# Performance work log

Measured on AMD Instinct MI355X. Metric: run time of the kernel, lower is better.

## Reference

```python
"""Bidirectional hybrid encoder trunk: DEPTH post-norm (DeepNorm) layers.

Each layer:
  z = x @ w_in  (single combined input projection, columns partitioned into
      [attention q | k | v | RG-LRU input | RG-LRU gelu gate | merge gate attn | merge gate rnn])
  branch A: banded-block sliding-window GQA (|i-j| <= 128) with partial rotary
            (first quarter of head dims, theta 5e5) and a learned per-head sink logit
  branch B: bidirectional RG-LRU (Griffin recurrent block): per-direction short
            width-4 depthwise conv (causal forward / anti-causal backward) and
            per-direction RG-LRU, directions summed, times gelu gate branch
  merge   : m = sigmoid(g_a) * (A @ w_proj_attn) + sigmoid(g_r) * (B @ w_proj_rnn)
  x <- LN(alpha * x + m @ w_out)
  channel mixer: GeGLU MLP with centred width-3 depthwise conv on the gate branch
  per-layer embedding: sigmoid(x @ w_ple_gate) * (p[i] @ w_ple)
  x <- LN(alpha * x + ffn(x) + ple)

Inputs: x (BATCH, SEQ, D_MODEL), p (DEPTH, BATCH, SEQ, 256), weights stacked over DEPTH.
Output: (BATCH, SEQ, D_MODEL).
"""
import jax, jax.numpy as jnp
from jax import lax
import numpy as np

D_MODEL = 1024
BATCH = 8
SEQ = 2048
DEPTH = 4

N_HEADS = 8
N_KV_HEADS = 2
HEAD_DIM = 128
Q_GROUP = N_HEADS // N_KV_HEADS
WINDOW = 128
BLOCK = 128
ROPE_THETA = 500000.0
ROPE_DIM = HEAD_DIM // 4
D_RNN = D_MODEL
N_RNN_BLOCKS = 4
RNN_BLOCK_W = D_RNN // N_RNN_BLOCKS
RNN_CONV_W = 4
RG_C = 8.0
D_FF = 3 * D_MODEL
FFN_CONV_W = 3
D_PLE = 256
LN_EPS = 1e-5
DN_ALPHA = (2 * DEPTH) ** 0.25
DN_BETA = (8 * DEPTH) ** -0.25

Q_WIDTH = N_HEADS * HEAD_DIM
KV_WIDTH = N_KV_HEADS * HEAD_DIM
IN_SIZES = (Q_WIDTH, KV_WIDTH, KV_WIDTH, D_RNN, D_RNN, D_MODEL, D_MODEL)
D_IN = sum(IN_SIZES)


def layer_norm(x, g, b):
    xf = x.astype(jnp.float32)
    mu = jnp.mean(xf, axis=-1, keepdims=True)
    var = jnp.mean(jnp.square(xf - mu), axis=-1, keepdims=True)
    y = (xf - mu) * lax.rsqrt(var + LN_EPS) * g.astype(jnp.float32) + b.astype(jnp.float32)
    return y.astype(x.dtype)


def rope_tables(seq_len, dtype):
    pos = jnp.arange(seq_len, dtype=jnp.float32)
    inv = ROPE_THETA ** (-jnp.arange(0, ROPE_DIM, 2, dtype=jnp.float32) / ROPE_DIM)
    ang = pos[:, None] * inv[None, :]
    return jnp.cos(ang).astype(dtype), jnp.sin(ang).astype(dtype)


def partial_rope(x, cos, sin):
    half = ROPE_DIM // 2
    x1, x2, rest = x[..., :half], x[..., half:ROPE_DIM], x[..., ROPE_DIM:]
    c = cos[None, :, None, :]
    s = sin[None, :, None, :]
    return jnp.concatenate([x1 * c - x2 * s, x2 * c + x1 * s, rest], axis=-1)


def band_blocks(t):
    bsz, s = t.shape[:2]
    nb = s // BLOCK
    tp = jnp.pad(t, ((0, 0), (BLOCK, BLOCK), (0, 0), (0, 0)))
    tb = tp.reshape(bsz, nb + 2, BLOCK, *t.shape[2:])
    return jnp.concatenate([tb[:, :-2], tb[:, 1:-1], tb[:, 2:]], axis=2)


def local_attention(q, k, v, sink):
    bsz, s = q.shape[:2]
    nb = s // BLOCK
    qb = q.reshape(bsz, nb, BLOCK, N_KV_HEADS, Q_GROUP, HEAD_DIM)
    kb = band_blocks(k)
    vb = band_blocks(v)
    logits = jnp.einsum('bnqhgd,bnkhd->bnhgqk', qb, kb,
                        preferred_element_type=jnp.float32) * (HEAD_DIM ** -0.5)
    qi = jnp.arange(BLOCK)[:, None]
    kj = jnp.arange(3 * BLOCK)[None, :]
    band = jnp.abs(kj - BLOCK - qi) <= WINDOW
    kpos = jnp.arange(nb)[:, None] * BLOCK - BLOCK + jnp.arange(3 * BLOCK)[None, :]
    in_range = (kpos >= 0) & (kpos < s)
    valid = band[None] & in_range[:, None, :]
    logits = jnp.where(valid[None, :, None, None], logits, -1e30)
    sink_col = jnp.broadcast_to(
        sink.astype(jnp.float32).reshape(1, 1, N_KV_HEADS, Q_GROUP, 1, 1),
        logits.shape[:-1] + (1,))
    probs = jax.nn.softmax(jnp.concatenate([logits, sink_col], axis=-1), axis=-1)[..., :-1]
    out = jnp.einsum('bnhgqk,bnkhd->bnqhgd', probs.astype(v.dtype), vb)
    return out.reshape(bsz, s, Q_WIDTH)


def directional_conv(x, w, b, reverse):
    kw = w.shape[0]
    s = x.shape[1]
    if reverse:
        xp = jnp.pad(x, ((0, 0), (0, kw - 1), (0, 0)))
        y = sum(w[k] * xp[:, k:k + s] for k in range(kw))
    else:
        xp = jnp.pad(x, ((0, 0), (kw - 1, 0), (0, 0)))
        y = sum(w[k] * xp[:, kw - 1 - k:kw - 1 - k + s] for k in range(kw))
    return y + b


def centred_conv(x, w, b):
    kw = w.shape[0]
    s = x.shape[1]
    pad = (kw - 1) // 2
    xp = jnp.pad(x, ((0, 0), (pad, pad), (0, 0)))
    return sum(w[k] * xp[:, k:k + s] for k in range(kw)) + b


def rg_lru(x, w_a, b_a, w_x, b_x, lam, reverse):
    bsz, s, c = x.shape
    xb = x.reshape(bsz, s, N_RNN_BLOCKS, RNN_BLOCK_W)
    gate_a = jax.nn.sigmoid(jnp.einsum('bsnc,ncd->bsnd', xb, w_a).reshape(bsz, s, c) + b_a)
    gate_x = jax.nn.sigmoid(jnp.einsum('bsnc,ncd->bsnd', xb, w_x).reshape(bsz, s, c) + b_x)
    log_a = -RG_C * gate_a.astype(jnp.float32) * jax.nn.softplus(-lam.astype(jnp.float32))
    a = jnp.exp(log_a)
    mult = jnp.sqrt(-jnp.expm1(2.0 * log_a))
    start = jnp.arange(s) == (s - 1 if reverse else 0)
    mult = jnp.where(start[None, :, None], 1.0, mult)
    u = x.astype(jnp.float32) * gate_x.astype(jnp.float32) * mult

    def combine(left, right):
        a_l, b_l = left
        a_r, b_r = right
        return a_l * a_r, a_r * b_l + b_r

    _, h = lax.associative_scan(combine, (a, u), reverse=reverse, axis=1)
    return h.astype(x.dtype)


def setup_inputs(seed: int = 0) -> dict:
    key = jax.random.key(seed)
    ks = jax.random.split(key, 32)
    f32 = jnp.float32
    L = DEPTH

    def nrm(k, shape, scale):
        return jax.random.normal(k, shape, f32) * scale

    rad = jax.random.uniform(ks[10], (L, 2, D_RNN), f32, 0.9, 0.999)
    return {
        "x": jax.random.normal(ks[0], (BATCH, SEQ, D_MODEL), f32),
        "p": jax.random.normal(ks[1], (DEPTH, BATCH, SEQ, D_PLE), f32),
        "ln_in_g": 1.0 + nrm(ks[2], (D_MODEL,), 0.02),
        "ln_in_b": nrm(ks[3], (D_MODEL,), 0.02),
        "w_in": nrm(ks[4], (L, D_MODEL, D_IN), D_MODEL ** -0.5),
        "attn_sink": nrm(ks[5], (L, N_HEADS), 0.5),
        "rnn_conv_w": nrm(ks[6], (L, 2, RNN_CONV_W, D_RNN), RNN_CONV_W ** -0.5),
        "rnn_conv_b": nrm(ks[7], (L, 2, D_RNN), 0.02),
        "rg_w_a": nrm(ks[8], (L, 2, N_RNN_BLOCKS, RNN_BLOCK_W, RNN_BLOCK_W), RNN_BLOCK_W ** -0.5),
        "rg_b_a": nrm(ks[9], (L, 2, D_RNN), 0.02),
        "rg_w_x": nrm(ks[11], (L, 2, N_RNN_BLOCKS, RNN_BLOCK_W, RNN_BLOCK_W), RNN_BLOCK_W ** -0.5),
        "rg_b_x": nrm(ks[12], (L, 2, D_RNN), 0.02),
        "rg_lambda": jnp.log(rad) - jnp.log1p(-rad),
        "w_proj_attn": nrm(ks[13], (L, Q_WIDTH, D_MODEL), Q_WIDTH ** -0.5),
        "w_proj_rnn": nrm(ks[14], (L, D_RNN, D_MODEL), D_RNN ** -0.5),
        "w_out": nrm(ks[15], (L, D_MODEL, D_MODEL), DN_BETA * D_MODEL ** -0.5),
        "ln1_g": 1.0 + nrm(ks[16], (L, D_MODEL), 0.02),
        "ln1_b": nrm(ks[17], (L, D_MODEL), 0.02),
        "w_up": nrm(ks[18], (L, D_MODEL, 2 * D_FF), D_MODEL ** -0.5),
        "ffn_conv_w": nrm(ks[19], (L, FFN_CONV_W, D_FF), FFN_CONV_W ** -0.5),
        "ffn_conv_b": nrm(ks[20], (L, D_FF), 0.02),
        "w_down": nrm(ks[21], (L, D_FF, D_MODEL), DN_BETA * D_FF ** -0.5),
        "w_ple": nrm(ks[22], (L, D_PLE, D_MODEL), DN_BETA * D_PLE ** -0.5),
        "w_ple_gate": nrm(ks[23], (L, D_MODEL, D_MODEL), D_MODEL ** -0.5),
        "ln2_g": 1.0 + nrm(ks[24], (L, D_MODEL), 0.02),
        "ln2_b": nrm(ks[25], (L, D_MODEL), 0.02),
    }


def reference(x, p, ln_in_g, ln_in_b, w_in, attn_sink, rnn_conv_w, rnn_conv_b,
              rg_w_a, rg_b_a, rg_w_x, rg_b_x, rg_lambda, w_proj_attn, w_proj_rnn,
              w_out, ln1_g, ln1_b, w_up, ffn_conv_w, ffn_conv_b, w_down,
              w_ple, w_ple_gate, ln2_g, ln2_b):
    bsz, s, _ = x.shape
    cos, sin = rope_tables(s, x.dtype)
    split_points = np.cumsum(IN_SIZES)[:-1].tolist()
    h = layer_norm(x, ln_in_g, ln_in_b)
    for i in range(DEPTH):
        z = h @ w_in[i]
        q, k, v, xr, yr, ga, gr = jnp.split(z, split_points, axis=-1)
        q = partial_rope(q.reshape(bsz, s, N_HEADS, HEAD_DIM), cos, sin)
        k = partial_rope(k.reshape(bsz, s, N_KV_HEADS, HEAD_DIM), cos, sin)
        v = v.reshape(bsz, s, N_KV_HEADS, HEAD_DIM)
        attn = local_attention(q, k, v, attn_sink[i])

        xf = directional_conv(xr, rnn_conv_w[i, 0], rnn_conv_b[i, 0], False)
        xb = directional_conv(xr, rnn_conv_w[i, 1], rnn_conv_b[i, 1], True)
        hr = (rg_lru(xf, rg_w_a[i, 0], rg_b_a[i, 0], rg_w_x[i, 0], rg_b_x[i, 0], rg_lambda[i, 0], False)
              + rg_lru(xb, rg_w_a[i, 1], rg_b_a[i, 1], rg_w_x[i, 1], rg_b_x[i, 1], rg_lambda[i, 1], True))
        rnn = hr * jax.nn.gelu(yr)

        merged = (jax.nn.sigmoid(ga) * (attn @ w_proj_attn[i])
                  + jax.nn.sigmoid(gr) * (rnn @ w_proj_rnn[i]))
        h = layer_norm(DN_ALPHA * h + merged @ w_out[i], ln1_g[i], ln1_b[i])

        gate, val = jnp.split(h @ w_up[i], 2, axis=-1)
        gate = centred_conv(gate, ffn_conv_w[i], ffn_conv_b[i])
        ffn = (jax.nn.gelu(gate) * val) @ w_down[i]
        ple = jax.nn.sigmoid(h @ w_ple_gate[i]) * (p[i] @ w_ple[i])
        h = layer_norm(DN_ALPHA * h + ffn + ple, ln2_g[i], ln2_b[i])
    return h
```

## Files before the change

kernel.hip:

```cpp
#include <hip/hip_runtime.h>
#include <hip/hip_cooperative_groups.h>
#include <cstdio>
#include <cstdint>
namespace cg = cooperative_groups;

#define LAS __attribute__((address_space(3)))
#define DI __device__ __forceinline__
typedef unsigned short bf16;
typedef short bf16x8 __attribute__((ext_vector_type(8)));
typedef float f32x4 __attribute__((ext_vector_type(4)));
typedef float f32x16 __attribute__((ext_vector_type(16)));
typedef unsigned u32x4 __attribute__((ext_vector_type(4)));
typedef unsigned u32x2 __attribute__((ext_vector_type(2)));
typedef __bf16 bf16x2_t __attribute__((ext_vector_type(2)));
typedef float f32x2_t __attribute__((ext_vector_type(2)));

constexpr int BATCH = 8, SEQ = 2048, D = 1024, DEPTH = 4, M = BATCH * SEQ;
constexpr int NH = 8, NKV = 2, HD = 128, DIN = 5632, DFF = 3072, DPLE = 256;
constexpr float LN_EPS = 1e-5f;
constexpr float DN_ALPHA = 1.6817928305074290f;
constexpr float LOG2E = 1.4426950408889634f;
constexpr float QSCALE = 0.08838834764831845f * LOG2E;

constexpr size_t MiB = 1u << 20;
constexpr size_t WS_ROPE = 0;
constexpr size_t WS_BAR = 512 * 1024;
constexpr size_t WS_W = 1 * MiB;
constexpr size_t W_IN = 0, W_G = W_IN + (size_t)DIN * D, W_PA = W_G + 8 * 512 * 256, W_PR = W_PA + (size_t)D * D, W_O = W_PR + (size_t)D * 2 * D,
                 W_UP = W_O + (size_t)D * D, W_DN = W_UP + (size_t)2 * DFF * D, W_PLE = W_DN + (size_t)D * DFF, W_PG = W_PLE + (size_t)D * DPLE, W_END = W_PG + (size_t)D * D;
static_assert(W_END * 2 <= 42 * MiB, "weights");
constexpr size_t WS_PB = WS_W + 42 * MiB;
constexpr size_t WS_HB = WS_PB + 8 * MiB;
constexpr size_t WS_Z = WS_HB + 32 * MiB;
constexpr size_t WS_ATT = WS_Z + 176 * MiB;
constexpr size_t WS_XFB = WS_ATT + 32 * MiB;
constexpr size_t WS_EXTRA = WS_XFB + 64 * MiB;
constexpr size_t WS_END = WS_EXTRA + 64 * MiB;
static_assert(WS_END <= 440 * MiB, "ws");
constexpr size_t Z_Q = 0, Z_K = (size_t)M * 1024, Z_V = (size_t)M * 1280, Z_XR = (size_t)M * 1536, Z_GY = (size_t)M * 2560, Z_SA = (size_t)M * 3584, Z_SR = (size_t)M * 4608;

constexpr int LDS_BYTES = 135168;

DI unsigned pk2(float lo, float hi) { f32x2_t v = {lo, hi}; bf16x2_t b = __builtin_convertvector(v, bf16x2_t); return __builtin_bit_cast(unsigned, b); }
DI float bflo(unsigned u) { return __uint_as_float(u << 16); }
DI float bfhi(unsigned u) { return __uint_as_float(u & 0xffff0000u); }
DI float sigm(float x) { return __builtin_amdgcn_rcpf(1.f + __builtin_amdgcn_exp2f(-LOG2E * x)); }
DI float gelu_t(float x) { const float u = 0.7978845608028654f * (x + 0.044715f * x * x * x); return x * sigm(2.f * u); }
DI void unpack8(const u32x4 w, float (&v)[8]) { v[0] = bflo(w.x); v[1] = bfhi(w.x); v[2] = bflo(w.y); v[3] = bfhi(w.y); v[4] = bflo(w.z); v[5] = bfhi(w.z); v[6] = bflo(w.w); v[7] = bfhi(w.w); }
DI u32x4 pack8(const float (&v)[8]) { u32x4 w; w.x = pk2(v[0], v[1]); w.y = pk2(v[2], v[3]); w.z = pk2(v[4], v[5]); w.w = pk2(v[6], v[7]); return w; }
DI float shx(float v, int mask, int lane) { return __int_as_float(__builtin_amdgcn_ds_bpermute((lane ^ mask) << 2, __float_as_int(v))); }
DI float wave_sum(float v, int lane) {
#pragma unroll
    for (int o = 1; o < 64; o <<= 1) v += shx(v, o, lane);
    return v;
}
DI int get_tid(int wid_s) { int l; asm volatile("v_mbcnt_lo_u32_b32 %0, -1, 0\n\tv_mbcnt_hi_u32_b32 %0, -1, %0" : "=v"(l)); return wid_s * 64 + l; }
#define LDS_WAIT() asm volatile("s_waitcnt lgkmcnt(0)" ::: "memory")

namespace pg8 {
constexpr int BM = 256, BK = 64, HALF = 128, HTB = HALF * BK * 2, NXCD = 8, WGM = 8;
DI int lds_byte(int r, int c) { const int st = (r >> 4) * 2 + (c >> 5), rr = r & 15, cc = c & 31, ob = rr * 64 + cc * 2; return st * 1024 + (ob ^ (((ob >> 9) & 1) << 5)); }
DI void stage_rc(int b, int& R, int& C) { const int st = b / 1024, sb = b % 1024, swz = sb ^ (((sb >> 9) & 1) << 5); R = (st >> 1) * 16 + swz / 64; C = (st & 1) * 32 + (swz % 64) / 2; }
DI int perm32(int rho) { const int n = rho >> 4, i = rho & 15; return 8 * (i >> 2) + 4 * n + (i & 3); }
struct Unit { int pm, pn, g; };

struct TileOrder {
    int nM, nN, nwg, G, c; const char* Ab; const char* Bb; size_t atile, btile;
    DI void init(int Mr, int N, int G_, int c_, const void* A, int lda, const void* Bt, int K) { nM = Mr / BM; nN = N / BM; nwg = nM * nN; G = G_; c = c_; Ab = (const char*)A; Bb = (const char*)Bt; atile = (size_t)BM * lda * 2; btile = (size_t)BM * K * 2; }
    DI bool next(int i, Unit& u) const {
        const int L = i * G + c; if (L >= nwg) return false;
        int wgid = L; { const int q = nwg / NXCD, r = nwg % NXCD, xcd = wgid % NXCD, off = wgid / NXCD; wgid = (xcd < r ? xcd * (q + 1) : r * (q + 1) + (xcd - r) * q) + off; }
        const int nig = WGM * nN, gid = wgid / nig, fm = gid * WGM, gsz = (nM - fm) < WGM ? (nM - fm) : WGM;
        u.pm = fm + ((wgid % nig) % gsz); u.pn = (wgid % nig) / gsz; u.g = 0; return true;
    }
// ... 179 lines not shown
    bf16* O;
    DI void operator()(EPI_ARGS) const {
        EPI_FOR_ROWS {
            const int row = EPI_ROW;
#pragma unroll
            for (int bj = 0; bj < 2; ++bj) {
                const int col = u.pn * 256 + bj * 128 + wc * 32 + 8 * fq;
                float v[8] = EPI_V8(bj);
                if constexpr (MODE == EP_UP) { *(u32x4*)(O + (size_t)row * (2 * DFF) + col) = pack8(v); }
                else {
                    const size_t off = (size_t)row * 1024 + col;
                    if constexpr (MODE == EP_PA) { float s[8]; unpack8(*(const u32x4*)(S + off), s);
                        *(f32x4*)(F + off) = (f32x4){v[0] * s[0], v[1] * s[1], v[2] * s[2], v[3] * s[3]}; *(f32x4*)(F + off + 4) = (f32x4){v[4] * s[4], v[5] * s[5], v[6] * s[6], v[7] * s[7]}; }
                    if constexpr (MODE == EP_PR) { float s[8]; unpack8(*(const u32x4*)(S + off), s); const f32x4 t0 = *(const f32x4*)(F + off), t1 = *(const f32x4*)(F + off + 4);
                        float r[8] = {t0[0] + v[0] * s[0], t0[1] + v[1] * s[1], t0[2] + v[2] * s[2], t0[3] + v[3] * s[3], t1[0] + v[4] * s[4], t1[1] + v[5] * s[5], t1[2] + v[6] * s[6], t1[3] + v[7] * s[7]};
                        *(u32x4*)(O + off) = pack8(r); }
                    if constexpr (MODE == EP_OUT) { const f32x4 t0 = *(const f32x4*)(F + off), t1 = *(const f32x4*)(F + off + 4);
                        *(f32x4*)(F + off) = (f32x4){DN_ALPHA * t0[0] + v[0], DN_ALPHA * t0[1] + v[1], DN_ALPHA * t0[2] + v[2], DN_ALPHA * t0[3] + v[3]};
                        *(f32x4*)(F + off + 4) = (f32x4){DN_ALPHA * t1[0] + v[4], DN_ALPHA * t1[1] + v[5], DN_ALPHA * t1[2] + v[6], DN_ALPHA * t1[3] + v[7]}; }
                    if constexpr (MODE == EP_PLE1) { *(f32x4*)(F + off) = (f32x4){v[0], v[1], v[2], v[3]}; *(f32x4*)(F + off + 4) = (f32x4){v[4], v[5], v[6], v[7]}; }
                    if constexpr (MODE == EP_PLE2) { const f32x4 p0 = *(const f32x4*)(F + off), p1 = *(const f32x4*)(F + off + 4); const f32x4 t0 = *(const f32x4*)(TR + off), t1 = *(const f32x4*)(TR + off + 4);
                        *(f32x4*)(TR + off) = (f32x4){DN_ALPHA * t0[0] + sigm(v[0]) * p0[0], DN_ALPHA * t0[1] + sigm(v[1]) * p0[1], DN_ALPHA * t0[2] + sigm(v[2]) * p0[2], DN_ALPHA * t0[3] + sigm(v[3]) * p0[3]};
                        *(f32x4*)(TR + off + 4) = (f32x4){DN_ALPHA * t1[0] + sigm(v[4]) * p1[0], DN_ALPHA * t1[1] + sigm(v[5]) * p1[1], DN_ALPHA * t1[2] + sigm(v[6]) * p1[2], DN_ALPHA * t1[3] + sigm(v[7]) * p1[3]}; }
                    if constexpr (MODE == EP_DOWN) { const f32x4 t0 = *(const f32x4*)(F + off), t1 = *(const f32x4*)(F + off + 4);
                        *(f32x4*)(F + off) = (f32x4){t0[0] + v[0], t0[1] + v[1], t0[2] + v[2], t0[3] + v[3]}; *(f32x4*)(F + off + 4) = (f32x4){t1[0] + v[4], t1[1] + v[5], t1[2] + v[6], t1[3] + v[7]}; }
                }
            }
            if constexpr (MODE == EP_PLE2 || MODE == EP_PR) __builtin_amdgcn_sched_barrier(0);
            else if constexpr (MODE != EP_UP && MODE != EP_PLE1) { if (m & 1) __builtin_amdgcn_sched_barrier(0); }
        }
    }
};

DI void ln_rows(const float* src, float* dstf, bf16* dstb, const float* g, const float* bt, int gw, int NGW, int lane) {
    for (int mrow = gw; mrow < M; mrow += NGW) {
        const f32x4* xr = (const f32x4*)(src + (size_t)mrow * D) + lane;
        f32x4 v[4]; float s = 0.f;
#pragma unroll
        for (int j = 0; j < 4; ++j) { v[j] = xr[64 * j]; s += (v[j].x + v[j].y) + (v[j].z + v[j].w); }
        const float mean = wave_sum(s, lane) * (1.f / D); float s2 = 0.f;
#pragma unroll
        for (int j = 0; j < 4; ++j) { v[j] = v[j] - mean; s2 += (v[j].x * v[j].x + v[j].y * v[j].y) + (v[j].z * v[j].z + v[j].w * v[j].w); }
        const float rstd = __builtin_amdgcn_rsqf(wave_sum(s2, lane) * (1.f / D) + LN_EPS);
        f32x4* of = (f32x4*)(dstf + (size_t)mrow * D) + lane; u32x2* ob = (u32x2*)(dstb + (size_t)mrow * D) + lane;
#pragma unroll
        for (int j = 0; j < 4; ++j) { const f32x4 gg = ((const f32x4*)g)[lane + 64 * j], bb = ((const f32x4*)bt)[lane + 64 * j];
            const f32x4 y = v[j] * rstd * gg + bb; of[64 * j] = y; ob[64 * j] = (u32x2){pk2(y.x, y.y), pk2(y.z, y.w)}; }
    }
}
DI void tr_item(const float* W, int N, bf16* WT, int ldt, int rowmode, int dup, LAS float* scr, int kb, int nb, int lane) {
    const int k0 = 64 * kb, n0 = 32 * nb;
#pragma unroll 8
    for (int i = 0; i < 32; ++i) { const int kk = 2 * i + (lane >> 5); scr[kk * 33 + (lane & 31)] = W[(size_t)(k0 + kk) * N + n0 + (lane & 31)]; }
    LDS_WAIT(); asm volatile("" ::: "memory");
    const int c = lane & 7;
#pragma unroll
    for (int j = 0; j < 4; ++j) { const int n = (lane >> 3) + 8 * j; const LAS float* s = scr + (8 * c) * 33 + n;
        u32x4 o; o.x = pk2(s[0 * 33], s[1 * 33]); o.y = pk2(s[2 * 33], s[3 * 33]); o.z = pk2(s[4 * 33], s[5 * 33]); o.w = pk2(s[6 * 33], s[7 * 33]);
        const int nn = n0 + n; const int row = rowmode == 0 ? nn : ((nn >> 7) * 256 + (rowmode - 1) * 128 + (nn & 127));
        *(u32x4*)(WT + (size_t)row * ldt + k0 + 8 * c) = o; if (dup) *(u32x4*)(WT + (size_t)row * ldt + 1024 + k0 + 8 * c) = o; }
    LDS_WAIT(); asm volatile("" ::: "memory");
}
struct InPtrs { const float* in[26]; };
typedef const __attribute__((address_space(4))) unsigned char* kptr_t;
#define INP(i) (*(const float* const __attribute__((address_space(4)))*)(kp + 8 * (i)))
DI void convert_layer(kptr_t kp, unsigned char* ws, int l, LAS unsigned char* lds, int gw, int NGW, int wave, int lane) {
    LAS float* scr = (LAS float*)(lds + wave * 8448);
    bf16* Wb = (bf16*)(ws + WS_W);
    constexpr int I_IN = 16 * 176, I_G = 32, I_SQ = 16 * 32, I_UP = 16 * 192, I_DN = 48 * 32, I_PLE = 4 * 32;
    constexpr int NIT = I_IN + 16 * I_G + 3 * I_SQ + I_UP + I_DN + I_PLE + I_SQ;
    for (int it = gw; it < NIT; it += NGW) {
        int r = it;
        if (r < I_IN) { tr_item(INP(4) + (size_t)l * D * DIN, DIN, Wb + W_IN, D, 0, 0, scr, r / 176, r % 176, lane); continue; } r -= I_IN;
        if (r < 8 * I_G) { const int g = r / I_G, q = r % I_G; tr_item(INP(8) + ((size_t)l * 8 + g) * 65536, 256, Wb + W_G + (size_t)g * 512 * 256, 256, 1, 0, scr, q / 8, q % 8, lane); continue; } r -= 8 * I_G;
        if (r < 8 * I_G) { const int g = r / I_G, q = r % I_G; tr_item(INP(10) + ((size_t)l * 8 + g) * 65536, 256, Wb + W_G + (size_t)g * 512 * 256, 256, 2, 0, scr, q / 8, q % 8, lane); continue; } r -= 8 * I_G;
        if (r < I_SQ) { tr_item(INP(13) + (size_t)l * D * D, D, Wb + W_PA, D, 0, 0, scr, r / 32, r % 32, lane); continue; } r -= I_SQ;
        if (r < I_SQ) { tr_item(INP(14) + (size_t)l * D * D, D, Wb + W_PR, 2 * D, 0, 1, scr, r / 32, r % 32, lane); continue; } r -= I_SQ;
        if (r < I_SQ) { tr_item(INP(15) + (size_t)l * D * D, D, Wb + W_O, D, 0, 0, scr, r / 32, r % 32, lane); continue; } r -= I_SQ;
        if (r < I_UP) { tr_item(INP(18) + (size_t)l * D * 2 * DFF, 2 * DFF, Wb + W_UP, D, 0, 0, scr, r / 192, r % 192, lane); continue; } r -= I_UP;
        if (r < I_DN) { tr_item(INP(21) + (size_t)l * DFF * D, D, Wb + W_DN, DFF, 0, 0, scr, r / 32, r % 32, lane); continue; } r -= I_DN;
        if (r < I_PLE) { tr_item(INP(22) + (size_t)l * DPLE * D, D, Wb + W_PLE, DPLE, 0, 0, scr, r / 32, r % 32, lane); continue; } r -= I_PLE;
        tr_item(INP(23) + (size_t)l * D * D, D, Wb + W_PG, D, 0, 0, scr, r / 32, r % 32, lane);
    }
    const float* P = INP(1) + (size_t)l * M * DPLE; bf16* PB = (bf16*)(ws + WS_PB);
    for (size_t i = (size_t)gw * 64 + lane; i < (size_t)M * DPLE / 8; i += (size_t)NGW * 64) {
        const f32x4 a = ((const f32x4*)P)[2 * i], b = ((const f32x4*)P)[2 * i + 1];
        ((u32x4*)PB)[i] = (u32x4){pk2(a.x, a.y), pk2(a.z, a.w), pk2(b.x, b.y), pk2(b.z, b.w)};
    }
}
DI void rope_table(float* rope, int gtid, int nthr) {
    for (int i = gtid; i < SEQ * 16; i += nthr) {
        const int pos = i >> 4, j = i & 15;
        const float inv = exp2f(-(float)j * (18.931568569324174f / 16.0f));
        const float ang = (float)pos * inv;
        const double rev = (double)ang * 0.15915494309189535; const float fr = (float)(rev - floor(rev));
        rope[2 * i] = __builtin_amdgcn_cosf(fr); rope[2 * i + 1] = __builtin_amdgcn_sinf(fr);
    }
}
DI void conv_phase(const int wid_s, const bf16* xr, bf16* XFB, const float* cw, const float* cb, int c, int G) {
    const int tid = get_tid(wid_s); const int cg8 = (tid & 127) * 8, sub = tid >> 7;
    for (int it = c; it < M / 32; it += G) {
        const int r0 = it * 32 + sub * 8; const int t0 = r0 & (SEQ - 1);
        u32x4 xin[14];
#pragma unroll
        for (int i = 0; i < 14; ++i) { const int t = t0 - 3 + i; xin[i] = (t >= 0 && t < SEQ) ? *(const u32x4*)(xr + (size_t)(r0 - 3 + i) * 1024 + cg8) : (u32x4){0u, 0u, 0u, 0u}; }
#pragma unroll
        for (int dir = 0; dir < 2; ++dir) {
            float w[4][8], b8[8];
#pragma unroll
            for (int k = 0; k < 4; ++k) { const f32x4 w0 = *(const f32x4*)(cw + (dir * 4 + k) * 1024 + cg8), w1 = *(const f32x4*)(cw + (dir * 4 + k) * 1024 + cg8 + 4);
                w[k][0] = w0.x; w[k][1] = w0.y; w[k][2] = w0.z; w[k][3] = w0.w; w[k][4] = w1.x; w[k][5] = w1.y; w[k][6] = w1.z; w[k][7] = w1.w; }
            { const f32x4 w0 = *(const f32x4*)(cb + dir * 1024 + cg8), w1 = *(const f32x4*)(cb + dir * 1024 + cg8 + 4);
// ... 109 lines not shown
        const int cgp = it & 15, dir = (it >> 4) & 1, b = it >> 5;
        const int ch = cgp * 64 + cp * 2;
        const size_t rb = (size_t)b * SEQ;
        const bf16* la = LA + ((size_t)dir * M + rb) * 1024 + ch; const bf16* uu = U + ((size_t)dir * M + rb) * 1024 + ch;
        const bf16* gp = gy + rb * 1024 + ch; bf16* hp = HG + rb * 2048 + dir * 1024 + ch;
        const int sbase = sgi * 128;
        float P0 = 1.f, P1 = 1.f, H0 = 0.f, H1 = 0.f;
        for (int j0 = 0; j0 < 128; j0 += 8) {
            unsigned lv[8], uv[8];
#pragma unroll
            for (int j = 0; j < 8; ++j) { const int sidx = sbase + j0 + j; const int t = dir ? (SEQ - 1 - sidx) : sidx; lv[j] = *(const unsigned*)(la + (size_t)t * 1024); uv[j] = *(const unsigned*)(uu + (size_t)t * 1024); }
#pragma unroll
            for (int j = 0; j < 8; ++j) { const float a0 = __builtin_amdgcn_exp2f(bflo(lv[j])), a1 = __builtin_amdgcn_exp2f(bfhi(lv[j]));
                H0 = a0 * H0 + bflo(uv[j]); H1 = a1 * H1 + bfhi(uv[j]); P0 *= a0; P1 *= a1; }
        }
        __syncthreads();
        sP[sgi * 64 + cp * 2] = P0; sP[sgi * 64 + cp * 2 + 1] = P1; sH[sgi * 64 + cp * 2] = H0; sH[sgi * 64 + cp * 2 + 1] = H1;
        __syncthreads();
        float c0 = 0.f, c1 = 0.f;
        for (int s = 0; s < sgi; ++s) { c0 = sP[s * 64 + cp * 2] * c0 + sH[s * 64 + cp * 2]; c1 = sP[s * 64 + cp * 2 + 1] * c1 + sH[s * 64 + cp * 2 + 1]; }
        H0 = c0; H1 = c1;
        for (int j0 = 0; j0 < 128; j0 += 8) {
            unsigned lv[8], uv[8], gv[8];
#pragma unroll
            for (int j = 0; j < 8; ++j) { const int sidx = sbase + j0 + j; const int t = dir ? (SEQ - 1 - sidx) : sidx; lv[j] = *(const unsigned*)(la + (size_t)t * 1024); uv[j] = *(const unsigned*)(uu + (size_t)t * 1024); gv[j] = *(const unsigned*)(gp + (size_t)t * 1024); }
#pragma unroll
            for (int j = 0; j < 8; ++j) { const int sidx = sbase + j0 + j; const int t = dir ? (SEQ - 1 - sidx) : sidx;
                const float a0 = __builtin_amdgcn_exp2f(bflo(lv[j])), a1 = __builtin_amdgcn_exp2f(bfhi(lv[j]));
                H0 = a0 * H0 + bflo(uv[j]); H1 = a1 * H1 + bfhi(uv[j]);
                *(unsigned*)(hp + (size_t)t * 2048) = pk2(H0 * bflo(gv[j]), H1 * bfhi(gv[j])); }
        }
    }
}
DI void geglu_phase(const int wid_s, const bf16* UP, bf16* ACT, const float* fw, const float* fb, int c, int G) {
    const int nthr = G * 512; const int tid = get_tid(wid_s);
    for (int i = c * 512 + tid; i < (M / 8) * 384; i += nthr) {
        const int cg8 = (i % 384) * 8, r0 = (i / 384) * 8, t0 = r0 & (SEQ - 1);
        float w[3][8], b8[8];
#pragma unroll
        for (int k = 0; k < 3; ++k) { const f32x4 w0 = *(const f32x4*)(fw + k * DFF + cg8), w1 = *(const f32x4*)(fw + k * DFF + cg8 + 4);
            w[k][0] = w0.x; w[k][1] = w0.y; w[k][2] = w0.z; w[k][3] = w0.w; w[k][4] = w1.x; w[k][5] = w1.y; w[k][6] = w1.z; w[k][7] = w1.w; }
        { const f32x4 w0 = *(const f32x4*)(fb + cg8), w1 = *(const f32x4*)(fb + cg8 + 4); b8[0] = w0.x; b8[1] = w0.y; b8[2] = w0.z; b8[3] = w0.w; b8[4] = w1.x; b8[5] = w1.y; b8[6] = w1.z; b8[7] = w1.w; }
        u32x4 gin[10];
#pragma unroll
        for (int q = 0; q < 10; ++q) { const int t = t0 - 1 + q; gin[q] = (t >= 0 && t < SEQ) ? *(const u32x4*)(UP + (size_t)(r0 - 1 + q) * (2 * DFF) + cg8) : (u32x4){0u, 0u, 0u, 0u}; }
#pragma unroll
        for (int j = 0; j < 8; ++j) {
            float o[8], vv[8]; unpack8(*(const u32x4*)(UP + (size_t)(r0 + j) * (2 * DFF) + DFF + cg8), vv);
#pragma unroll
            for (int e = 0; e < 8; ++e) o[e] = b8[e];
#pragma unroll
            for (int k = 0; k < 3; ++k) { float xv[8]; unpack8(gin[j + k], xv);
#pragma unroll
                for (int e = 0; e < 8; ++e) o[e] += w[k][e] * xv[e]; }
#pragma unroll
            for (int e = 0; e < 8; ++e) o[e] = gelu_t(o[e]) * vv[e];
            *(u32x4*)(ACT + (size_t)(r0 + j) * DFF + cg8) = pack8(o);
        }
    }
}

#define XB_TMO      128
#define XB_XCNT(j)  (256  + 64 * (j))
#define XB_XSUB(j)  (1280 + 64 * (j))
#define XB_XGEN(j)  (2304 + 64 * (j))
#define XB_TOP      3328
#define XB_TOPGEN   3392
#define XCD_BAR_WORDS 3456
#define XB_SPIN_CAP (1u << 18)

__device__ __forceinline__ unsigned xb_ld(unsigned* p)              { return __hip_atomic_load(p, __ATOMIC_RELAXED, __HIP_MEMORY_SCOPE_AGENT); }
__device__ __forceinline__ unsigned xb_add(unsigned* p, unsigned v) { return __hip_atomic_fetch_add(p, v, __ATOMIC_RELAXED, __HIP_MEMORY_SCOPE_AGENT); }
__device__ __forceinline__ unsigned xb_xcc_id() { return (unsigned)__builtin_amdgcn_s_getreg((3 << 11) | 20) & 0xFu; }
#define XB_SPIN(cond, bar) do { unsigned _sp = 0; while (cond) { __builtin_amdgcn_s_sleep(1); \
    if ((++_sp & 255u) == 0u) { if (xb_ld(&(bar)[XB_TMO])) break; if (_sp > XB_SPIN_CAP) { atomicAdd(&(bar)[XB_TMO], 1u); break; } } } } while (0)

struct XcdBarrier {
    unsigned* bar; unsigned x;
    volatile LAS unsigned* st;
};

__device__ __forceinline__ XcdBarrier xcd_barrier_post(unsigned* bar, volatile LAS unsigned* st, int tid) {
    XcdBarrier b; b.bar = bar; b.x = xb_xcc_id(); b.st = st;
    if (tid == 0) (void)xb_add(&bar[XB_XCNT(b.x)], 1u);
    return b;
}
__device__ __forceinline__ void xcd_barrier_complete(unsigned* bar, unsigned x, unsigned& nloc, unsigned& nx) {
    const unsigned G = gridDim.x * gridDim.y * gridDim.z;
    unsigned sum, cnt, mine, sp = 0u;
    for (;;) {
        sum = 0u; cnt = 0u; mine = 0u;
#pragma unroll
        for (unsigned j = 0; j < 16; ++j) { const unsigned c = xb_ld(&bar[XB_XCNT(j)]); sum += c; cnt += (c > 0u) ? 1u : 0u; mine = (j == x) ? c : mine; }
        if (sum == G) break;
// ... 7 lines not shown
    asm volatile("s_waitcnt vmcnt(0)" ::: "memory");
    __syncthreads();
    if (tid == 0) {
        unsigned* bar = b.bar;
        __builtin_amdgcn_s_waitcnt(0);
        unsigned nloc = b.st[0], nx = b.st[1];
        if (nloc == 0u) { xcd_barrier_complete(bar, b.x, nloc, nx); b.st[0] = nloc; b.st[1] = nx; }
        const unsigned old = xb_add(&bar[XB_XSUB(b.x)], 1u);
        const unsigned gen = old / nloc;
        if (old + 1u == (gen + 1u) * nloc) {
            __builtin_amdgcn_fence(__ATOMIC_RELEASE, "agent");
            asm volatile("s_waitcnt vmcnt(0)" ::: "memory");
            const unsigned og = xb_add(&bar[XB_TOP], 1u);
            const unsigned tg = og / nx;
            if (og + 1u == (tg + 1u) * nx) xb_add(&bar[XB_TOPGEN], 1u);
            else XB_SPIN(xb_ld(&bar[XB_TOPGEN]) == tg, bar);
            __builtin_amdgcn_fence(__ATOMIC_ACQUIRE, "agent");
            xb_add(&bar[XB_XGEN(b.x)], 1u);
            asm volatile("s_waitcnt vmcnt(0)" ::: "memory");
        } else {
            XB_SPIN(xb_ld(&bar[XB_XGEN(b.x)]) == gen, bar);
            __builtin_amdgcn_fence(__ATOMIC_ACQUIRE, "agent");
            asm volatile("s_waitcnt vmcnt(0)" ::: "memory");
        }
    }
    __syncthreads();
}

struct Args { InPtrs I; float* out; unsigned char* ws; int ph_lo, ph_hi; };
#ifndef ONLY
#define ONLY -1
#endif
#define CASE_ON(n) if constexpr (ONLY < 0 || ONLY == (n))
constexpr int PH_PER_LAYER = 11, N_PHASES = 1 + DEPTH * PH_PER_LAYER;

__global__ void __launch_bounds__(512, 2) fwd_kernel(Args args) {
    extern __shared__ __attribute__((aligned(16))) unsigned char lds_raw[];
    LAS unsigned char* lds = (LAS unsigned char*)lds_raw;
    cg::grid_group grid = cg::this_grid();
    const int wid_s = __builtin_amdgcn_readfirstlane((int)threadIdx.x >> 6);
    XcdBarrier bar;
    {
        const int tid0 = get_tid(wid_s);
        unsigned* barw = (unsigned*)(args.ws + WS_BAR);
        volatile LAS unsigned* st = (volatile LAS unsigned*)(lds + 131072 + 64);
        if (blockIdx.x == 0) for (int i = tid0; i < XCD_BAR_WORDS; i += 512) __hip_atomic_store(barw + i, 0u, __ATOMIC_RELAXED, __HIP_MEMORY_SCOPE_AGENT);
        if (tid0 < 2) st[tid0] = 0u;
        __syncthreads();
        grid.sync();
        bar = xcd_barrier_post(barw, st, tid0);
    }
    for (int ph = args.ph_lo; ph < args.ph_hi; ++ph) {
        kptr_t kp = (kptr_t)__builtin_amdgcn_kernarg_segment_ptr(); asm volatile("" : "+s"(kp));
        float* trunk = *(float* const __attribute__((address_space(4)))*)(kp + 208);
        unsigned char* ws = *(unsigned char* const __attribute__((address_space(4)))*)(kp + 216);
        const int wave = wid_s;
        int G = gridDim.x, c = blockIdx.x; asm volatile("" : "+s"(G), "+s"(c));
        const int gw = c * 8 + wave, NGW = G * 8;
        float* rope = (float*)(ws + WS_ROPE);
        bf16* Wb = (bf16*)(ws + WS_W); bf16* PB = (bf16*)(ws + WS_PB); bf16* HB = (bf16*)(ws + WS_HB); bf16* Z = (bf16*)(ws + WS_Z);
        bf16* ATT = (bf16*)(ws + WS_ATT); bf16* XFB = (bf16*)(ws + WS_XFB); bf16* UB = (bf16*)(ws + WS_EXTRA); float* T = (float*)(ws + WS_EXTRA);
        bf16* LAb = Z; bf16* HG = XFB; bf16* UP = Z; bf16* ACT = XFB;
        if (ph > args.ph_lo) { xcd_barrier(bar, get_tid(wid_s));
#ifdef PROBE_SYNC2
            xcd_barrier(bar, get_tid(wid_s));
#endif
        }
        if (ph == 0) { CASE_ON(100) {
            const int tid = get_tid(wid_s), lane = tid & 63;
            convert_layer(kp, ws, 0, lds, gw, NGW, wave, lane);
            ln_rows(INP(0), trunk, HB, INP(2), INP(3), gw, NGW, lane);
            rope_table(rope, c * 512 + tid, G * 512); }
            continue;
        }
        const int l = (ph - 1) / PH_PER_LAYER, k = (ph - 1) % PH_PER_LAYER;
#ifndef PROBE_DUP
#define PROBE_DUP 0
#endif
        for (int rep = 0; rep < 1 + ((PROBE_DUP >> k) & 1); ++rep) {
        if (rep) xcd_barrier(bar, get_tid(wid_s));
        switch (k) {
        case 0: CASE_ON(0) {
            pg8::TileOrder S; S.init(M, DIN, G, c, HB, D, Wb + W_IN, D);
            EpiIn E{Z, rope};
            pg8::gemm_phase(lds, wid_s, D, D, S, E);
        } break;
        case 1: CASE_ON(1) {
            attn_phase(wid_s, lds, Z + Z_Q, Z + Z_K, Z + Z_V, ATT, INP(5) + l * NH, c, G);
            conv_phase(wid_s, Z + Z_XR, XFB, INP(6) + (size_t)l * 2 * 4 * D, INP(7) + (size_t)l * 2 * D, c, G);
        } break;
        case 2: CASE_ON(2) {
            pg8::GateOrder S{G, c, (const char*)XFB, (const char*)(Wb + W_G)};
            EpiGate E{XFB, LAb, UB, INP(9) + (size_t)l * 2 * D, INP(11) + (size_t)l * 2 * D, INP(12) + (size_t)l * 2 * D};
            pg8::gemm_phase(lds, wid_s, 256, 1024, S, E);
        } break;
        case 3: CASE_ON(3) {
            scan_phase(wid_s, lds, LAb, UB, Z + Z_GY, HG, c, G);
        } break;
        case 4: CASE_ON(4) {
#if !defined(SUB) || SUB==0
            { pg8::TileOrder S; S.init(M, D, G, c, ATT, D, Wb + W_PA, D); EpiX<EP_PA> E{T, nullptr, Z + Z_SA, nullptr}; pg8::gemm_phase(lds, wid_s, D, D, S, E); }
#endif
#if !defined(SUB) || SUB==1
            { pg8::TileOrder S; S.init(M, D, G, c, HG, 2 * D, Wb + W_PR, 2 * D); EpiX<EP_PR> E{T, nullptr, Z + Z_SR, HB}; pg8::gemm_phase(lds, wid_s, 2 * D, 2 * D, S, E); }
#endif
        } break;
        case 5: CASE_ON(5) {
            pg8::TileOrder S; S.init(M, D, G, c, HB, D, Wb + W_O, D); EpiX<EP_OUT> E{trunk, nullptr, nullptr, nullptr}; pg8::gemm_phase(lds, wid_s, D, D, S, E);
        } break;
        case 6: CASE_ON(6) {
            const int lane = get_tid(wid_s) & 63;
            ln_rows(trunk, trunk, HB, INP(16) + (size_t)l * D, INP(17) + (size_t)l * D, gw, NGW, lane);
        } break;
        case 7: CASE_ON(7) {
#if !defined(SUB7) || SUB7==0
            { pg8::TileOrder S; S.init(M, D, G, c, PB, DPLE, Wb + W_PLE, DPLE); EpiX<EP_PLE1> E{T, nullptr, nullptr, nullptr}; pg8::gemm_phase(lds, wid_s, DPLE, DPLE, S, E); }
#endif
#if !defined(SUB7) || SUB7==1
            { pg8::TileOrder S; S.init(M, D, G, c, HB, D, Wb + W_PG, D); EpiX<EP_PLE2> E{T, trunk, nullptr, nullptr}; pg8::gemm_phase(lds, wid_s, D, D, S, E); }
#endif
#if !defined(SUB7) || SUB7==2
            { pg8::TileOrder S; S.init(M, 2 * DFF, G, c, HB, D, Wb + W_UP, D); EpiX<EP_UP> E{nullptr, nullptr, nullptr, UP}; pg8::gemm_phase(lds, wid_s, D, D, S, E); }
#endif
        } break;
        case 8: CASE_ON(8) {
            geglu_phase(wid_s, UP, ACT, INP(19) + (size_t)l * 3 * DFF, INP(20) + (size_t)l * DFF, c, G);
        } break;
        case 9: CASE_ON(9) {
            pg8::TileOrder S; S.init(M, D, G, c, ACT, DFF, Wb + W_DN, DFF); EpiX<EP_DOWN> E{trunk, nullptr, nullptr, nullptr}; pg8::gemm_phase(lds, wid_s, DFF, DFF, S, E);
        } break;
        case 10: CASE_ON(10) {
            const int lane = get_tid(wid_s) & 63;
            ln_rows(trunk, trunk, HB, INP(24) + (size_t)l * D, INP(25) + (size_t)l * D, gw, NGW, lane);
            if (l + 1 < DEPTH) convert_layer(kp, ws, l + 1, lds, gw, NGW, wave, lane);
        } break;
        }
        }
    }
}

extern "C" void kernel_launch(void* const* d_in, const int* in_sizes, int n_in, void* d_out, int out_size, void* d_ws, size_t ws_size, hipStream_t stream) {
    static int grid = 0;
    if (grid == 0) {
        if (n_in != 26 || out_size != M * D || ws_size < WS_END) { fprintf(stderr, "kernel_launch: unexpected sizes n_in %d out %d ws %zu\n", n_in, out_size, ws_size); grid = -1; return; }
        int dev = 0, cus = 0, per_cu = 0;
        hipGetDevice(&dev); hipDeviceGetAttribute(&cus, hipDeviceAttributeMultiprocessorCount, dev);
        if (hipFuncSetAttribute((const void*)fwd_kernel, hipFuncAttributeMaxDynamicSharedMemorySize, LDS_BYTES) != hipSuccess) { fprintf(stderr, "kernel_launch: hipFuncSetAttribute failed\n"); grid = -1; return; }
        hipOccupancyMaxActiveBlocksPerMultiprocessor(&per_cu, (const void*)fwd_kernel, 512, LDS_BYTES);
        (void)hipGetLastError();
        if (per_cu < 1) per_cu = 1;
        grid = cus * 1;
        if (grid > 256) grid = 256;
        fprintf(stderr, "kernel_launch: cus %d per_cu %d grid %d ws %zu\n", cus, per_cu, grid, ws_size);
    }
    if (grid < 0) return;
    Args a{};
    for (int i = 0; i < 26; ++i) a.I.in[i] = (const float*)d_in[i];
    a.out = (float*)d_out; a.ws = (unsigned char*)d_ws; a.ph_lo = 0; a.ph_hi = N_PHASES;
    void* kargs[] = {&a};
    hipError_t e = hipLaunchCooperativeKernel((const void*)fwd_kernel, dim3(grid), dim3(512), kargs, LDS_BYTES, stream);
    if (e != hipSuccess) fprintf(stderr, "kernel_launch: cooperative launch failed: %s\n", hipGetErrorString(e));
}
```

Before: 4.709 ms.

## Fuse GeGLU conv and gating into up-projection GEMM epilogue with boundary fixup

The up-projection weights are interleaved so each GEMM tile holds matching gate and value columns. The epilogue then applies the centred width-3 conv, gelu and gating in registers, using DPP lane rotations and an LDS exchange across wave row groups. Rows at tile boundaries are saved to a side buffer and patched in a small fixup pass merged into the PLE phase. This removes the separate geglu pass and the round trip of the full up-projection output through memory, at the cost of a heavier epilogue, more LDS, and an extra fixup step.

```diff
diff --git a/kernel.hip b/kernel.hip
--- a/kernel.hip
+++ b/kernel.hip
@@ -39,7 +39,7 @@
 static_assert(WS_END <= 440 * MiB, "ws");
 constexpr size_t Z_Q = 0, Z_K = (size_t)M * 1024, Z_V = (size_t)M * 1280, Z_XR = (size_t)M * 1536, Z_GY = (size_t)M * 2560, Z_SA = (size_t)M * 3584, Z_SR = (size_t)M * 4608;
 
-constexpr int LDS_BYTES = 135168;
+constexpr int LDS_BYTES = 139264;
 
 DI unsigned pk2(float lo, float hi) { f32x2_t v = {lo, hi}; bf16x2_t b = __builtin_convertvector(v, bf16x2_t); return __builtin_bit_cast(unsigned, b); }
 DI float bflo(unsigned u) { return __uint_as_float(u << 16); }
@@ -285,6 +285,78 @@
     }
 };
 
+DI float dpp_ror1(float v) { return __int_as_float(__builtin_amdgcn_update_dpp(0, __float_as_int(v), 0x121, 0xf, 0xf, false)); }
+DI float dpp_ror15(float v) { return __int_as_float(__builtin_amdgcn_update_dpp(0, __float_as_int(v), 0x12F, 0xf, 0xf, false)); }
+constexpr size_t SIDE_STRIDE = 3 * DFF;
+struct EpiUpG {
+    bf16* ACT; float* SIDE; const float* fw; const float* fb; LAS float* xch;
+    DI void operator()(EPI_ARGS) const {
+        const int ch0 = u.pn * 128 + wc * 32 + 8 * fq;
+        float w0[8], w1[8], w2[8], bb[8];
+        { const f32x4 a0 = *(const f32x4*)(fw + ch0), a1 = *(const f32x4*)(fw + ch0 + 4), b0 = *(const f32x4*)(fw + DFF + ch0), b1 = *(const f32x4*)(fw + DFF + ch0 + 4),
+                      c0 = *(const f32x4*)(fw + 2 * DFF + ch0), c1 = *(const f32x4*)(fw + 2 * DFF + ch0 + 4), d0 = *(const f32x4*)(fb + ch0), d1 = *(const f32x4*)(fb + ch0 + 4);
+#pragma unroll
+          for (int e = 0; e < 4; ++e) { w0[e] = a0[e]; w0[e + 4] = a1[e]; w1[e] = b0[e]; w1[e + 4] = b1[e]; w2[e] = c0[e]; w2[e + 4] = c1[e]; bb[e] = d0[e]; bb[e + 4] = d1[e]; } }
+#pragma unroll
+        for (int ai = 0; ai < 2; ++ai) { const int gi = 2 * ai + wr;
+            if (fr == 0) { LAS float* p = xch + ((gi * 4 + wc) * 2 + 0) * 32 + 8 * fq; *(LAS f32x4*)p = acc[ai][0][0][0]; *(LAS f32x4*)(p + 4) = acc[ai][0][0][1]; }
+            if (fr == 15) { LAS float* p = xch + ((gi * 4 + wc) * 2 + 1) * 32 + 8 * fq; *(LAS f32x4*)p = acc[ai][0][3][0]; *(LAS f32x4*)(p + 4) = acc[ai][0][3][1]; } }
+        LDS_WAIT(); __builtin_amdgcn_s_barrier(); asm volatile("" ::: "memory");
+        const bool seq_first = (u.pm & 7) == 0, seq_last = (u.pm & 7) == 7;
+#pragma unroll
+        for (int ai = 0; ai < 2; ++ai) { const int gi = 2 * ai + wr;
+            float pf[8], nf[8];
+#pragma unroll
+            for (int e = 0; e < 8; ++e) { pf[e] = 0.f; nf[e] = 0.f; }
+            if (gi > 0) { const LAS float* p = xch + (((gi - 1) * 4 + wc) * 2 + 1) * 32 + 8 * fq; const f32x4 a = *(const LAS f32x4*)p, b = *(const LAS f32x4*)(p + 4);
+#pragma unroll
+                for (int e = 0; e < 4; ++e) { pf[e] = a[e]; pf[e + 4] = b[e]; } }
+            if (gi < 3) { const LAS float* p = xch + (((gi + 1) * 4 + wc) * 2 + 0) * 32 + 8 * fq; const f32x4 a = *(const LAS f32x4*)p, b = *(const LAS f32x4*)(p + 4);
+#pragma unroll
+                for (int e = 0; e < 4; ++e) { nf[e] = a[e]; nf[e + 4] = b[e]; } }
+#pragma unroll
+            for (int m = 0; m < 4; ++m) {
+                const int row = EPI_ROW;
+                float cv[8], o[8];
+#pragma unroll
+                for (int e = 0; e < 8; ++e) {
+                    const float g = acc[ai][0][m][e >> 2][e & 3];
+                    const float upn = dpp_ror1(g), dnn = dpp_ror15(g);
+                    const float upe = (m > 0) ? dpp_ror1(acc[ai][0][m > 0 ? m - 1 : 0][e >> 2][e & 3]) : pf[e];
+                    const float dne = (m < 3) ? dpp_ror15(acc[ai][0][m < 3 ? m + 1 : 3][e >> 2][e & 3]) : nf[e];
+                    const float up = (fr == 0) ? upe : upn, dn = (fr == 15) ? dne : dnn;
+                    cv[e] = bb[e] + w0[e] * up + w1[e] * g + w2[e] * dn;
+                    o[e] = gelu_t(cv[e]) * acc[ai][1][m][e >> 2][e & 3];
+                }
+                *(u32x4*)(ACT + (size_t)row * DFF + ch0) = pack8(o);
+                if (gi == 0 && m == 0 && fr == 0 && !seq_first) { float* sp = SIDE + ((size_t)u.pm * 2 + 0) * SIDE_STRIDE + ch0;
+                    *(f32x4*)sp = (f32x4){cv[0], cv[1], cv[2], cv[3]}; *(f32x4*)(sp + 4) = (f32x4){cv[4], cv[5], cv[6], cv[7]};
+                    *(f32x4*)(sp + DFF) = acc[ai][1][m][0]; *(f32x4*)(sp + DFF + 4) = acc[ai][1][m][1]; *(f32x4*)(sp + 2 * DFF) = acc[ai][0][m][0]; *(f32x4*)(sp + 2 * DFF + 4) = acc[ai][0][m][1]; }
+                if (gi == 3 && m == 3 && fr == 15 && !seq_last) { float* sp = SIDE + ((size_t)u.pm * 2 + 1) * SIDE_STRIDE + ch0;
+                    *(f32x4*)sp = (f32x4){cv[0], cv[1], cv[2], cv[3]}; *(f32x4*)(sp + 4) = (f32x4){cv[4], cv[5], cv[6], cv[7]};
+                    *(f32x4*)(sp + DFF) = acc[ai][1][m][0]; *(f32x4*)(sp + DFF + 4) = acc[ai][1][m][1]; *(f32x4*)(sp + 2 * DFF) = acc[ai][0][m][0]; *(f32x4*)(sp + 2 * DFF + 4) = acc[ai][0][m][1]; }
+                __builtin_amdgcn_sched_barrier(0);
+            }
+        }
+    }
+};
+DI void geglu_fix(const int wid_s, bf16* ACT, const float* SIDE, const float* fw, const float* fb, int c, int G) {
+    const int tid = get_tid(wid_s);
+    for (int i = c * 512 + tid; i < 63 * (DFF / 4); i += G * 512) {
+        const int pm = i / (DFF / 4), ch = (i % (DFF / 4)) * 4;
+        if ((pm & 7) == 7) continue;
+        const float* sl = SIDE + ((size_t)pm * 2 + 1) * SIDE_STRIDE + ch;
+        const float* sf = SIDE + ((size_t)(pm + 1) * 2 + 0) * SIDE_STRIDE + ch;
+        const f32x4 pl = *(const f32x4*)sl, vl = *(const f32x4*)(sl + DFF), gl = *(const f32x4*)(sl + 2 * DFF);
+        const f32x4 pf = *(const f32x4*)sf, vf = *(const f32x4*)(sf + DFF), gf = *(const f32x4*)(sf + 2 * DFF);
+        const f32x4 w0 = *(const f32x4*)(fw + ch), w2 = *(const f32x4*)(fw + 2 * DFF + ch);
+        float ol[4], of[4];
+#pragma unroll
+        for (int e = 0; e < 4; ++e) { ol[e] = gelu_t(pl[e] + w2[e] * gf[e]) * vl[e]; of[e] = gelu_t(pf[e] + w0[e] * gl[e]) * vf[e]; }
+        *(u32x2*)(ACT + (size_t)(pm * 256 + 255) * DFF + ch) = (u32x2){pk2(ol[0], ol[1]), pk2(ol[2], ol[3])};
+        *(u32x2*)(ACT + (size_t)(pm * 256 + 256) * DFF + ch) = (u32x2){pk2(of[0], of[1]), pk2(of[2], of[3])};
+    }
+}
 DI void ln_rows(const float* src, float* dstf, bf16* dstb, const float* g, const float* bt, int gw, int NGW, int lane) {
     for (int mrow = gw; mrow < M; mrow += NGW) {
         const f32x4* xr = (const f32x4*)(src + (size_t)mrow * D) + lane;
@@ -330,7 +402,8 @@
         if (r < I_SQ) { tr_item(INP(13) + (size_t)l * D * D, D, Wb + W_PA, D, 0, 0, scr, r / 32, r % 32, lane); continue; } r -= I_SQ;
         if (r < I_SQ) { tr_item(INP(14) + (size_t)l * D * D, D, Wb + W_PR, 2 * D, 0, 1, scr, r / 32, r % 32, lane); continue; } r -= I_SQ;
         if (r < I_SQ) { tr_item(INP(15) + (size_t)l * D * D, D, Wb + W_O, D, 0, 0, scr, r / 32, r % 32, lane); continue; } r -= I_SQ;
-        if (r < I_UP) { tr_item(INP(18) + (size_t)l * D * 2 * DFF, 2 * DFF, Wb + W_UP, D, 0, 0, scr, r / 192, r % 192, lane); continue; } r -= I_UP;
+        if (r < I_UP) { const int kb = r / 192, nb = r % 192, hf = nb >= 96;
+            tr_item(INP(18) + (size_t)l * D * 2 * DFF + hf * DFF, 2 * DFF, Wb + W_UP, D, 1 + hf, 0, scr, kb, nb - hf * 96, lane); continue; } r -= I_UP;
         if (r < I_DN) { tr_item(INP(21) + (size_t)l * DFF * D, D, Wb + W_DN, DFF, 0, 0, scr, r / 32, r % 32, lane); continue; } r -= I_DN;
         if (r < I_PLE) { tr_item(INP(22) + (size_t)l * DPLE * D, D, Wb + W_PLE, DPLE, 0, 0, scr, r / 32, r % 32, lane); continue; } r -= I_PLE;
         tr_item(INP(23) + (size_t)l * D * D, D, Wb + W_PG, D, 0, 0, scr, r / 32, r % 32, lane);
@@ -506,34 +579,6 @@
         }
     }
 }
-DI void geglu_phase(const int wid_s, const bf16* UP, bf16* ACT, const float* fw, const float* fb, int c, int G) {
-    const int nthr = G * 512; const int tid = get_tid(wid_s);
-    for (int i = c * 512 + tid; i < (M / 8) * 384; i += nthr) {
-        const int cg8 = (i % 384) * 8, r0 = (i / 384) * 8, t0 = r0 & (SEQ - 1);
-        float w[3][8], b8[8];
-#pragma unroll
-        for (int k = 0; k < 3; ++k) { const f32x4 w0 = *(const f32x4*)(fw + k * DFF + cg8), w1 = *(const f32x4*)(fw + k * DFF + cg8 + 4);
-            w[k][0] = w0.x; w[k][1] = w0.y; w[k][2] = w0.z; w[k][3] = w0.w; w[k][4] = w1.x; w[k][5] = w1.y; w[k][6] = w1.z; w[k][7] = w1.w; }
-        { const f32x4 w0 = *(const f32x4*)(fb + cg8), w1 = *(const f32x4*)(fb + cg8 + 4); b8[0] = w0.x; b8[1] = w0.y; b8[2] = w0.z; b8[3] = w0.w; b8[4] = w1.x; b8[5] = w1.y; b8[6] = w1.z; b8[7] = w1.w; }
-        u32x4 gin[10];
-#pragma unroll
-        for (int q = 0; q < 10; ++q) { const int t = t0 - 1 + q; gin[q] = (t >= 0 && t < SEQ) ? *(const u32x4*)(UP + (size_t)(r0 - 1 + q) * (2 * DFF) + cg8) : (u32x4){0u, 0u, 0u, 0u}; }
-#pragma unroll
-        for (int j = 0; j < 8; ++j) {
-            float o[8], vv[8]; unpack8(*(const u32x4*)(UP + (size_t)(r0 + j) * (2 * DFF) + DFF + cg8), vv);
-#pragma unroll
-            for (int e = 0; e < 8; ++e) o[e] = b8[e];
-#pragma unroll
-            for (int k = 0; k < 3; ++k) { float xv[8]; unpack8(gin[j + k], xv);
-#pragma unroll
-                for (int e = 0; e < 8; ++e) o[e] += w[k][e] * xv[e]; }
-#pragma unroll
-            for (int e = 0; e < 8; ++e) o[e] = gelu_t(o[e]) * vv[e];
-            *(u32x4*)(ACT + (size_t)(r0 + j) * DFF + cg8) = pack8(o);
-        }
-    }
-}
-
 #define XB_TMO      128
 #define XB_XCNT(j)  (256  + 64 * (j))
 #define XB_XSUB(j)  (1280 + 64 * (j))
@@ -607,7 +652,10 @@
 #define ONLY -1
 #endif
 #define CASE_ON(n) if constexpr (ONLY < 0 || ONLY == (n))
-constexpr int PH_PER_LAYER = 11, N_PHASES = 1 + DEPTH * PH_PER_LAYER;
+#ifndef PROBE_K
+#define PROBE_K -1
+#endif
+constexpr int PH_PER_LAYER = 11 + (PROBE_K >= 0 ? 1 : 0), N_PHASES = 1 + DEPTH * PH_PER_LAYER;
 
 __global__ void __launch_bounds__(512, 2) fwd_kernel(Args args) {
     extern __shared__ __attribute__((aligned(16))) unsigned char lds_raw[];
@@ -635,7 +683,7 @@
         float* rope = (float*)(ws + WS_ROPE);
         bf16* Wb = (bf16*)(ws + WS_W); bf16* PB = (bf16*)(ws + WS_PB); bf16* HB = (bf16*)(ws + WS_HB); bf16* Z = (bf16*)(ws + WS_Z);
         bf16* ATT = (bf16*)(ws + WS_ATT); bf16* XFB = (bf16*)(ws + WS_XFB); bf16* UB = (bf16*)(ws + WS_EXTRA); float* T = (float*)(ws + WS_EXTRA);
-        bf16* LAb = Z; bf16* HG = XFB; bf16* UP = Z; bf16* ACT = XFB;
+        bf16* LAb = Z; bf16* HG = XFB; bf16* ACT = Z; float* SIDE = (float*)(ws + WS_ATT);
         if (ph > args.ph_lo) { xcd_barrier(bar, get_tid(wid_s));
 #ifdef PROBE_SYNC2
             xcd_barrier(bar, get_tid(wid_s));
@@ -648,12 +696,7 @@
             rope_table(rope, c * 512 + tid, G * 512); }
             continue;
         }
-        const int l = (ph - 1) / PH_PER_LAYER, k = (ph - 1) % PH_PER_LAYER;
-#ifndef PROBE_DUP
-#define PROBE_DUP 0
-#endif
-        for (int rep = 0; rep < 1 + ((PROBE_DUP >> k) & 1); ++rep) {
-        if (rep) xcd_barrier(bar, get_tid(wid_s));
+        const int l = (ph - 1) / PH_PER_LAYER; int k = (ph - 1) % PH_PER_LAYER; if (PROBE_K >= 0 && k == 11) k = PROBE_K;
         switch (k) {
         case 0: CASE_ON(0) {
             pg8::TileOrder S; S.init(M, DIN, G, c, HB, D, Wb + W_IN, D);
@@ -688,18 +731,14 @@
             ln_rows(trunk, trunk, HB, INP(16) + (size_t)l * D, INP(17) + (size_t)l * D, gw, NGW, lane);
         } break;
         case 7: CASE_ON(7) {
-#if !defined(SUB7) || SUB7==0
+            pg8::TileOrder S; S.init(M, 2 * DFF, G, c, HB, D, Wb + W_UP, D);
+            EpiUpG E{ACT, SIDE, INP(19) + (size_t)l * 3 * DFF, INP(20) + (size_t)l * DFF, (LAS float*)(lds + 131072 + 1024)};
+            pg8::gemm_phase(lds, wid_s, D, D, S, E);
+        } break;
+        case 8: CASE_ON(8) {
+            geglu_fix(wid_s, ACT, SIDE, INP(19) + (size_t)l * 3 * DFF, INP(20) + (size_t)l * DFF, c, G);
             { pg8::TileOrder S; S.init(M, D, G, c, PB, DPLE, Wb + W_PLE, DPLE); EpiX<EP_PLE1> E{T, nullptr, nullptr, nullptr}; pg8::gemm_phase(lds, wid_s, DPLE, DPLE, S, E); }
-#endif
-#if !defined(SUB7) || SUB7==1
             { pg8::TileOrder S; S.init(M, D, G, c, HB, D, Wb + W_PG, D); EpiX<EP_PLE2> E{T, trunk, nullptr, nullptr}; pg8::gemm_phase(lds, wid_s, D, D, S, E); }
-#endif
-#if !defined(SUB7) || SUB7==2
-            { pg8::TileOrder S; S.init(M, 2 * DFF, G, c, HB, D, Wb + W_UP, D); EpiX<EP_UP> E{nullptr, nullptr, nullptr, UP}; pg8::gemm_phase(lds, wid_s, D, D, S, E); }
-#endif
-        } break;
-        case 8: CASE_ON(8) {
-            geglu_phase(wid_s, UP, ACT, INP(19) + (size_t)l * 3 * DFF, INP(20) + (size_t)l * DFF, c, G);
         } break;
         case 9: CASE_ON(9) {
             pg8::TileOrder S; S.init(M, D, G, c, ACT, DFF, Wb + W_DN, DFF); EpiX<EP_DOWN> E{trunk, nullptr, nullptr, nullptr}; pg8::gemm_phase(lds, wid_s, DFF, DFF, S, E);
@@ -709,7 +748,6 @@
             ln_rows(trunk, trunk, HB, INP(24) + (size_t)l * D, INP(25) + (size_t)l * D, gw, NGW, lane);
             if (l + 1 < DEPTH) convert_layer(kp, ws, l + 1, lds, gw, NGW, wave, lane);
         } break;
-        }
         }
     }
 }
```

After: 4.419 ms. 6.1% less time.
